# Optimization experiments

Hardware: AMD Instinct MI355X
Metric: run time of the kernel (lower is better)

## Reference

```python
import math
import jax, jax.numpy as jnp
from jax import lax
import numpy as np

D_MODEL = 1024
BATCH = 8
SEQ = 2048
DEPTH = 2

GRID_W = 64
CTX_LEN = 256
HEAD_DIM = 64
ROPE_FREQS_PER_AXIS = HEAD_DIM // 4
ROPE_BASE = 10000.0
EPS = 1e-6
FNET_GROUPS = 8
FNET_GROUP_DIM = 64
FNET_WIDTH = FNET_GROUPS * FNET_GROUP_DIM
RET_HEADS = 4
RET_QK_DIM = HEAD_DIM
RET_V_DIM = 2 * HEAD_DIM
RET_CHUNK = 128
DIFF_HEADS = 4
DIFF_QK_DIM = HEAD_DIM
DIFF_V_DIM = 2 * HEAD_DIM
Q_BLOCK = 128
N_BRANCHES = 3
N_EXPERTS = 16
EC_FACTOR = 2
EXPERT_HIDDEN = 2 * D_MODEL
N_MOD = 6
IN_WIDTHS = (FNET_WIDTH,
             RET_HEADS * RET_QK_DIM, RET_HEADS * RET_QK_DIM, RET_HEADS * RET_V_DIM, RET_HEADS * RET_V_DIM,
             DIFF_HEADS * 2 * DIFF_QK_DIM, DIFF_HEADS * 2 * DIFF_QK_DIM, DIFF_HEADS * DIFF_V_DIM,
             N_BRANCHES * D_MODEL)
IN_WIDTH = sum(IN_WIDTHS)
IN_SPLITS = tuple(int(s) for s in np.cumsum(IN_WIDTHS)[:-1])


def rms_norm(x, gain=None):
    xf = x.astype(jnp.float32)
    y = xf * lax.rsqrt(jnp.mean(xf * xf, axis=-1, keepdims=True) + EPS)
    if gain is not None:
        y = y * gain.astype(jnp.float32)
    return y.astype(x.dtype)


def head_layer_norm(o):
    mu = jnp.mean(o, axis=-1, keepdims=True)
    var = jnp.mean(jnp.square(o - mu), axis=-1, keepdims=True)
    return (o - mu) * lax.rsqrt(var + EPS)


def modulation(cvec, w_mod, b_mod):
    m = jax.nn.silu(cvec) @ w_mod + b_mod
    return jnp.split(m[..., None, :], N_MOD, axis=-1)


def adaln(h, shift, scale):
    return h * (1.0 + scale) + shift


def axial_rope(rows):
    row = jnp.repeat(jnp.arange(rows, dtype=jnp.float32), GRID_W)
    col = jnp.tile(jnp.arange(GRID_W, dtype=jnp.float32), rows)
    inv = ROPE_BASE ** (-jnp.arange(ROPE_FREQS_PER_AXIS, dtype=jnp.float32) / ROPE_FREQS_PER_AXIS)
    ang = jnp.concatenate([row[:, None] * inv, col[:, None] * inv], axis=-1)
    return jnp.cos(ang), jnp.sin(ang)


def apply_rope(x, cos, sin):
    shape = (cos.shape[0],) + (1,) * (x.ndim - 3) + (cos.shape[-1],)
    c = cos.reshape(shape).astype(x.dtype)
    s = sin.reshape(shape).astype(x.dtype)
    x1, x2 = jnp.split(x, 2, axis=-1)
    return jnp.concatenate([x1 * c - x2 * s, x2 * c + x1 * s], axis=-1)


def mixer_inputs(h, w_in, q_gain, k_gain, rope):
    B, N, _ = h.shape
    fo, rq, rk, rv, rg, dq, dk, dv, gates = jnp.split(h @ w_in, IN_SPLITS, axis=-1)
    rq = rq.reshape(B, N, RET_HEADS, RET_QK_DIM) * (RET_QK_DIM ** -0.5)
    rk = rk.reshape(B, N, RET_HEADS, RET_QK_DIM)
    rv = rv.reshape(B, N, RET_HEADS, RET_V_DIM)
    dq = rms_norm(dq.reshape(B, N, DIFF_HEADS, 2, DIFF_QK_DIM), q_gain)
    dk = rms_norm(dk.reshape(B, N, DIFF_HEADS, 2, DIFF_QK_DIM), k_gain)
    dv = dv.reshape(B, N, DIFF_HEADS, DIFF_V_DIM)
    if rope is not None:
        cos, sin = rope
        rq, rk = apply_rope(rq, cos, sin), apply_rope(rk, cos, sin)
        dq, dk = apply_rope(dq, cos, sin), apply_rope(dk, cos, sin)
    return fo, (rq, rk, rv, rg), (dq, dk, dv), gates


def fourier_mix(u):
    B, N, _ = u.shape
    g = u.reshape(B, N, FNET_GROUPS, FNET_GROUP_DIM).astype(jnp.float32)
    f = jnp.fft.fft2(g, axes=(1, 3), norm='ortho').real
    return f.reshape(B, N, FNET_WIDTH).astype(u.dtype)


def retention_scan(q, k, v, log_gamma, state0, include_diag):
    B, N, H, _ = q.shape
    dv = v.shape[-1]
    n_chunks = N // RET_CHUNK

    def to_chunks(t):
        return t.astype(jnp.float32).reshape(B, n_chunks, RET_CHUNK, H, t.shape[-1]).transpose(1, 0, 3, 2, 4)

    qc, kc, vc = to_chunks(q), to_chunks(k), to_chunks(v)
    lg = log_gamma.astype(jnp.float32)
    pos = jnp.arange(RET_CHUNK, dtype=jnp.float32)
    rel = pos[:, None] - pos[None, :]
    keep = (rel >= 0) if include_diag else (rel > 0)
    intra_decay = jnp.where(keep, jnp.exp(lg[:, None, None] * jnp.maximum(rel, 0.0)), 0.0)
    q_decay = jnp.exp(lg[:, None] * (pos + 1.0))[..., None]
    k_decay = jnp.exp(lg[:, None] * (RET_CHUNK - 1.0 - pos))[..., None]
    chunk_decay = jnp.exp(lg * RET_CHUNK)[:, None, None]

    def step(state, blk):
        qb, kb, vb = blk
        scores = jnp.einsum('bhid,bhjd->bhij', qb, kb) * intra_decay
        out = (jnp.einsum('bhij,bhje->bhie', scores, vb)
               + jnp.einsum('bhid,bhde->bhie', qb * q_decay, state))
        state = state * chunk_decay + jnp.einsum('bhjd,bhje->bhde', kb * k_decay, vb)
        return state, out

    state, out = lax.scan(step, state0.astype(jnp.float32), (qc, kc, vc))
    return out.transpose(1, 0, 3, 2, 4).reshape(B, N, H, dv), state


def bidirectional_retention(q, k, v, decays, state_f, state_b):
    out_f, s_f = retention_scan(q, k, v, decays[0], state_f, True)
    out_b, s_b = retention_scan(q[:, ::-1], k[:, ::-1], v[:, ::-1], decays[1], state_b, False)
    return out_f + out_b[:, ::-1], s_f, s_b


def retention_final_states(k, v, decays):
    N = k.shape[1]
    pos = jnp.arange(N, dtype=jnp.float32)
    lg = decays.astype(jnp.float32)
    w_f = jnp.exp(lg[0][None, :] * (N - 1.0 - pos)[:, None])
    w_b = jnp.exp(lg[1][None, :] * pos[:, None])
    kf, vf = k.astype(jnp.float32), v.astype(jnp.float32)
    s_f = jnp.einsum('nh,bnhd,bnhe->bhde', w_f, kf, vf)
    s_b = jnp.einsum('nh,bnhd,bnhe->bhde', w_b, kf, vf)
    return s_f, s_b


def retention_output(o, rg):
    B, N = o.shape[:2]
    return head_layer_norm(o).reshape(B, N, -1).astype(rg.dtype) * jax.nn.silu(rg)


def diff_attention_block(q, k, v, lam):
    s = jnp.einsum('bqhcd,bkhcd->bhcqk', q, k).astype(jnp.float32) * (DIFF_QK_DIM ** -0.5)
    p = jax.nn.softmax(s, axis=-1)
    a = p[:, :, 0] - lam * p[:, :, 1]
    return jnp.einsum('bhqk,bkhe->bqhe', a.astype(v.dtype), v)


def blockwise_diff_attention(q, k, v, lam):
    B, N = q.shape[:2]
    nq = N // Q_BLOCK
    qb = jnp.moveaxis(q.reshape((B, nq, Q_BLOCK) + q.shape[2:]), 1, 0)
    out = lax.map(lambda blk: diff_attention_block(blk, k, v, lam), qb)
    return jnp.moveaxis(out, 0, 1).reshape(B, N, DIFF_HEADS, DIFF_V_DIM)


def diff_output(o, lam_init):
    B, N = o.shape[:2]
    return (rms_norm(o) * (1.0 - lam_init)).reshape(B, N, -1)


def merge_branches(fo, ro, do, gate_logits, w_fo, w_ro, w_do, w_o):
    g_f, g_r, g_d = jnp.split(jax.nn.sigmoid(gate_logits), N_BRANCHES, axis=-1)
    return (g_f * (fo @ w_fo) + g_r * (ro @ w_ro) + g_d * (do @ w_do)) @ w_o


def expert_choice_moe(h, w_router, w_gate, w_up, w_down):
    B, N, D = h.shape
    cap = EC_FACTOR * N // N_EXPERTS
    aff = jax.nn.softmax((h @ w_router).astype(jnp.float32), axis=-1)
    top_w, top_idx = lax.top_k(jnp.swapaxes(aff, 1, 2), cap)
    xs = jax.vmap(lambda hb, ib: hb[ib])(h, top_idx)
    hid = jax.nn.silu(jnp.einsum('becd,edf->becf', xs, w_gate)) * jnp.einsum('becd,edf->becf', xs, w_up)
    ye = jnp.einsum('becf,efd->becd', hid, w_down) * top_w[..., None].astype(h.dtype)
    return jax.vmap(lambda ib, yb: jnp.zeros((N, D), yb.dtype).at[ib.reshape(-1)].add(yb.reshape(-1, D)))(top_idx, ye)


def setup_inputs(seed: int = 0) -> dict:
    key = jax.random.key(seed)
    ks = jax.random.split(key, 24)

    def normal(k, shape, scale):
        return jax.random.normal(k, shape, jnp.float32) * scale

    base_decay = jnp.asarray(np.log(1.0 - 2.0 ** (-5.0 - np.arange(RET_HEADS))), jnp.float32)
    mix_width = FNET_WIDTH
    return {
        'x': normal(ks[0], (BATCH, SEQ, D_MODEL), 1.0),
        'c': normal(ks[1], (BATCH, D_MODEL), 1.0),
        'ctx': normal(ks[2], (BATCH, CTX_LEN, D_MODEL), 1.0),
        'c_ctx': normal(ks[3], (D_MODEL,), 1.0),
        'w_mod': normal(ks[4], (DEPTH, D_MODEL, N_MOD * D_MODEL), 0.5 * D_MODEL ** -0.5),
        'b_mod': normal(ks[5], (DEPTH, N_MOD * D_MODEL), 0.02),
        'g_attn': 1.0 + normal(ks[6], (DEPTH, D_MODEL), 0.02),
        'g_ffn': 1.0 + normal(ks[7], (DEPTH, D_MODEL), 0.02),
        'w_in': normal(ks[8], (DEPTH, D_MODEL, IN_WIDTH), D_MODEL ** -0.5),
        'ret_decay': base_decay * (1.0 + normal(ks[9], (DEPTH, 2, RET_HEADS), 0.05)),
        'diff_qn': 1.0 + normal(ks[10], (DEPTH, DIFF_QK_DIM), 0.02),
        'diff_kn': 1.0 + normal(ks[11], (DEPTH, DIFF_QK_DIM), 0.02),
        'diff_lambda': normal(ks[12], (DEPTH, 4, DIFF_QK_DIM), 0.1),
        'w_fnet_o': normal(ks[13], (DEPTH, mix_width, D_MODEL), mix_width ** -0.5),
        'w_ret_o': normal(ks[14], (DEPTH, RET_HEADS * RET_V_DIM, D_MODEL), (RET_HEADS * RET_V_DIM) ** -0.5),
        'w_diff_o': normal(ks[15], (DEPTH, DIFF_HEADS * DIFF_V_DIM, D_MODEL), (DIFF_HEADS * DIFF_V_DIM) ** -0.5),
        'w_out': normal(ks[16], (DEPTH, D_MODEL, D_MODEL), D_MODEL ** -0.5),
        'w_router': normal(ks[17], (DEPTH, D_MODEL, N_EXPERTS), D_MODEL ** -0.5),
        'w_exp_gate': normal(ks[18], (DEPTH, N_EXPERTS, D_MODEL, EXPERT_HIDDEN), D_MODEL ** -0.5),
        'w_exp_up': normal(ks[19], (DEPTH, N_EXPERTS, D_MODEL, EXPERT_HIDDEN), D_MODEL ** -0.5),
        'w_exp_down': normal(ks[20], (DEPTH, N_EXPERTS, EXPERT_HIDDEN, D_MODEL), EXPERT_HIDDEN ** -0.5),
    }


def reference(x, c, ctx, c_ctx, w_mod, b_mod, g_attn, g_ffn, w_in, ret_decay, diff_qn, diff_kn, diff_lambda,
              w_fnet_o, w_ret_o, w_diff_o, w_out, w_router, w_exp_gate, w_exp_up, w_exp_down):
    B, N, _ = x.shape
    ROWS = N // GRID_W
    rope = axial_rope(ROWS)
    xc = ctx
    zero_state = jnp.zeros((B, RET_HEADS, RET_QK_DIM, RET_V_DIM), jnp.float32)
    for layer in range(DEPTH):
        last = layer == DEPTH - 1
        lam_init = 0.8 - 0.6 * math.exp(-0.3 * layer)
        lq1, lk1, lq2, lk2 = diff_lambda[layer].astype(jnp.float32)
        lam = jnp.exp(jnp.sum(lq1 * lk1)) - jnp.exp(jnp.sum(lq2 * lk2)) + lam_init
        mx = modulation(c, w_mod[layer], b_mod[layer])
        mc = modulation(c_ctx, w_mod[layer], b_mod[layer])
        decays = ret_decay[layer]
        branch_w = (w_fnet_o[layer], w_ret_o[layer], w_diff_o[layer], w_out[layer])
        moe_w = (w_router[layer], w_exp_gate[layer], w_exp_up[layer], w_exp_down[layer])

        hc = adaln(rms_norm(xc, g_attn[layer]), mc[0], mc[1])
        fc, (rqc, rkc, rvc, rgc), (dqc, dkc, dvc), gates_c = mixer_inputs(hc, w_in[layer], diff_qn[layer], diff_kn[layer], None)
        if last:
            s_f, s_b = retention_final_states(rkc, rvc, decays)
        else:
            ro_c, s_f, s_b = bidirectional_retention(rqc, rkc, rvc, decays, zero_state, zero_state)
            do_c = diff_attention_block(dqc, dkc, dvc, lam)
            mix_c = merge_branches(fourier_mix(fc), retention_output(ro_c, rgc), diff_output(do_c, lam_init), gates_c, *branch_w)
            xc_next = xc + mc[2] * mix_c
            h2c = adaln(rms_norm(xc_next, g_ffn[layer]), mc[3], mc[4])
            xc_next = xc_next + mc[5] * expert_choice_moe(h2c, *moe_w)

        h = adaln(rms_norm(x, g_attn[layer]), mx[0], mx[1])
# ... rest of the reference not shown
```

## Files before the change

### kernel.hip

```cpp
#include <hip/hip_runtime.h>
#include <cstdio>
#include <cstdint>

#ifndef PROBE_MASK
#define PROBE_MASK 0
#endif
#ifndef MK_MULTI_LAUNCH
#define MK_MULTI_LAUNCH 0
#endif

#define GAS __attribute__((address_space(1)))
#define LAS __attribute__((address_space(3)))
typedef unsigned short bf16;
typedef short bf16x8 __attribute__((ext_vector_type(8)));
typedef short s16x4 __attribute__((ext_vector_type(4)));
typedef float f32x4 __attribute__((ext_vector_type(4)));
typedef float f32x16 __attribute__((ext_vector_type(16)));
typedef unsigned u32x4 __attribute__((ext_vector_type(4)));
typedef unsigned u32x2 __attribute__((ext_vector_type(2)));
typedef float f32x2_t __attribute__((ext_vector_type(2)));
typedef __bf16 bf16x2_t __attribute__((ext_vector_type(2)));

constexpr int D = 1024, NB = 8, SEQ = 2048, CTX = 256, DEPTH = 2, GRIDW = 64;
constexpr int TC = NB * CTX, TL = NB * SEQ, TA = TC + TL;
constexpr int NPROJ = 6144;
constexpr int C_RQ = 0, C_RK = 256, C_RV = 512, C_RG = 1024, C_DQ = 1536, C_DK = 2048, C_DV = 2560, C_GATE = 3072;
constexpr int INW = 6656;
constexpr int NE = 16, EH = 2048;
constexpr float EPS = 1e-6f;
constexpr float LOG2E = 1.4426950408889634f;

constexpr size_t al(size_t x) { return (x + 0xFFFFFull) & ~0xFFFFFull; }
constexpr size_t WS_CTL = 0, CTL_BYTES = 1u << 20;
constexpr size_t WS_MOD = WS_CTL + CTL_BYTES;
constexpr size_t WS_ROPE = WS_MOD + al((size_t)DEPTH * 9 * 6 * D * 4);
constexpr size_t WS_AFF = WS_ROPE + al((size_t)2 * SEQ * 32 * 4);
constexpr size_t WS_INV = WS_AFF + al((size_t)TA * 16 * 4);
constexpr size_t WS_TOPW = WS_INV + al((size_t)TA * 16 * 4);
constexpr size_t WS_WIN = WS_TOPW + al((size_t)36864 * 4);
constexpr size_t WIN_L = (size_t)7168 * 1024 * 2;
constexpr size_t WS_WFO = WS_WIN + al(2 * WIN_L);
constexpr size_t WMG_ONE = (size_t)1024 * 512 * 2;
constexpr size_t WS_WOUT = WS_WFO + al(6 * WMG_ONE);
constexpr size_t WOUT_L = (size_t)1024 * 1024 * 2;
constexpr size_t WS_WGU = WS_WOUT + al(2 * WOUT_L);
constexpr size_t WGU_E = (size_t)4096 * 1024 * 2;
constexpr size_t WS_WD = WS_WGU + al(16 * WGU_E);
constexpr size_t WD_E = (size_t)1024 * 2048 * 2;
constexpr size_t WS_DFTL = WS_WD + al(16 * WD_E);
constexpr size_t WS_DFTC = WS_DFTL + al((size_t)2048 * 4096 * 2);
constexpr size_t WS_XR = WS_DFTC + al((size_t)256 * 512 * 2);
constexpr size_t WS_HB = WS_XR + al((size_t)TA * D * 4);
constexpr size_t WS_PROJ = WS_HB + al((size_t)TA * D * 2);
constexpr size_t WS_GT = WS_PROJ + al((size_t)TA * NPROJ * 2);
constexpr size_t WS_GTC = WS_GT + al((size_t)4096 * 4096 * 2);
constexpr size_t WS_FO = WS_GTC + al((size_t)4096 * 512 * 2);
constexpr size_t MIX_ONE = (size_t)TA * 512 * 2;
constexpr size_t WS_MIXB = WS_FO + al(3 * MIX_ONE);
constexpr size_t WS_XS = WS_MIXB + al((size_t)TA * D * 2);
constexpr size_t WS_END = WS_XS + al((size_t)36864 * D * 2);
constexpr size_t WS_HID = WS_PROJ;
constexpr size_t WS_YE = WS_XS;
static_assert((size_t)36864 * EH * 2 <= (size_t)TA * NPROJ * 2, "HID overlays PROJ");
static_assert(WS_END <= (size_t)1024 * 1024 * 1024, "workspace map must fit 1 GiB");

constexpr int CW_BAR = 4096;
constexpr int CW_QUEUE = 16384;

constexpr int RING_BYTES = 131072;
constexpr int LDSCTL_OFF = RING_BYTES, MISC_OFF = LDSCTL_OFF + 320;
constexpr int LDS_BYTES = 147456;

#define RLX_AGENT __ATOMIC_RELAXED, __HIP_MEMORY_SCOPE_AGENT
#define LDS_WAIT() asm volatile("s_waitcnt lgkmcnt(0)" ::: "memory")
#define VM_WAIT() asm volatile("s_waitcnt vmcnt(0)" ::: "memory")
__device__ __forceinline__ unsigned f2bf(float f) { unsigned u = __builtin_bit_cast(unsigned, f); return (u + 0x7fffu + ((u >> 16) & 1u)) >> 16; }
__device__ __forceinline__ unsigned pk2(float lo, float hi) { f32x2_t v = {lo, hi}; bf16x2_t b = __builtin_convertvector(v, bf16x2_t); return __builtin_bit_cast(unsigned, b); }
__device__ __forceinline__ float bflo(unsigned w) { return __builtin_bit_cast(float, w << 16); }
__device__ __forceinline__ float bfhi(unsigned w) { return __builtin_bit_cast(float, w & 0xffff0000u); }
__device__ __forceinline__ float bf2f(bf16 h) { return __builtin_bit_cast(float, (unsigned)h << 16); }
__device__ __forceinline__ float wave_sum(float v) {
#pragma unroll
    for (int o = 1; o < 64; o <<= 1) v += __shfl_xor(v, o);
    return v;
}
__device__ __forceinline__ float sigmoidf_(float x) { return __builtin_amdgcn_rcpf(1.0f + __builtin_amdgcn_exp2f(-x * LOG2E)); }
__device__ __forceinline__ float siluf_(float x) { return x * sigmoidf_(x); }

namespace pg8 {
constexpr int BM = 256, BK = 64, HALF = 128, HTB = HALF * BK * 2, STAGE_BYTES = 8 * HTB, NXCD = 8, WGM = 8;
__host__ __device__ __forceinline__ int lds_byte(int r, int c) { const int st = (r >> 4) * 2 + (c >> 5), rr = r & 15, cc = c & 31, ob = rr * 64 + cc * 2; return st * 1024 + (ob ^ (((ob >> 9) & 1) << 5)); }
__host__ __device__ __forceinline__ void stage_rc(int b, int& R, int& C) { const int st = b / 1024, sb = b % 1024, swz = sb ^ (((sb >> 9) & 1) << 5); R = (st >> 1) * 16 + swz / 64; C = (st & 1) * 32 + (swz % 64) / 2; }
__host__ __device__ __forceinline__ int perm32(int rho) { const int n = rho >> 4, i = rho & 15; return 8 * (i >> 2) + 4 * n + (i & 3); }

struct Unit { int pm, pn, tag; const char* A; const char* B; };

__device__ __forceinline__ bool grid_order(long L, int nM, int nN, int& pm, int& pn) {
    const int nwg = nM * nN; if (L >= nwg) return false;
    int wgid = (int)L; { const int q = nwg / NXCD, r = nwg % NXCD, xcd = wgid % NXCD, off = wgid / NXCD; wgid = (xcd < r ? xcd * (q + 1) : r * (q + 1) + (xcd - r) * q) + off; }
    const int nig = WGM * nN, gid = wgid / nig, fm = gid * WGM, gsz = (nM - fm) < WGM ? (nM - fm) : WGM;
    pm = fm + ((wgid % nig) % gsz); pn = (wgid % nig) / gsz; return true;
}

typedef f32x4 Acc[2][2][4][2];
__device__ __forceinline__ void zero_acc(Acc& acc) {
#pragma unroll
    for (int a = 0; a < 2; ++a)
#pragma unroll
        for (int b = 0; b < 2; ++b)
#pragma unroll
            for (int m = 0; m < 4; ++m)
#pragma unroll
                for (int n = 0; n < 2; ++n) acc[a][b][m][n] = (f32x4){0.f, 0.f, 0.f, 0.f};
// ... 141 lines not shown
__device__ __forceinline__ const float* inp(const Frame& F, int i) { return ((const float* const __attribute__((address_space(4)))*)F.karg)[i]; }
#define IN_X 0
#define IN_C 1
#define IN_CTX 2
#define IN_CCTX 3
#define IN_WMOD 4
#define IN_BMOD 5
#define IN_GATTN 6
#define IN_GFFN 7
#define IN_WIN 8
#define IN_RDEC 9
#define IN_QN 10
#define IN_KN 11
#define IN_LAMBDA 12
#define IN_WFO 13
#define IN_WRO 14
#define IN_WDO 15
#define IN_WOUT 16
#define IN_WROUTER 17
#define IN_WEG 18
#define IN_WEU 19
#define IN_WED 20

__device__ __forceinline__ int vec_of_row(int r) { return r < TC ? 8 : (r - TC) / SEQ; }
__device__ __forceinline__ const float* mod_ptr(const Frame& F, int layer, int v, int i) { return (const float*)(F.ws + WS_MOD) + ((size_t)(layer * 9 + v) * 6 + i) * D; }
__device__ __forceinline__ float lam_init_of(int layer) { return layer == 0 ? 0.2f : 0.8f - 0.6f * 0.74081822068171788f; }
__device__ __forceinline__ float lam_of(const Frame& F, int layer) {
    const float* L = inp(F, IN_LAMBDA) + (size_t)layer * 4 * 64; float s1 = 0.f, s2 = 0.f;
    for (int i = 0; i < 64; ++i) { s1 += L[i] * L[64 + i]; s2 += L[128 + i] * L[192 + i]; }
    return __expf(s1) - __expf(s2) + lam_init_of(layer);
}

__device__ __forceinline__ void transpose_item(const float* W, int ldw, int K, int k0, int n0src, bf16* WT, int dst_row0, LAS float* scr, int lane) {
#pragma unroll 8
    for (int i = 0; i < 32; ++i) { const int kk = 2 * i + (lane >> 5); scr[kk * 33 + (lane & 31)] = W[(size_t)(k0 + kk) * ldw + n0src + (lane & 31)]; }
    LDS_WAIT(); asm volatile("" ::: "memory");
    const int c = lane & 7;
#pragma unroll
    for (int j = 0; j < 4; ++j) { const int n = (lane >> 3) + 8 * j; const LAS float* s = scr + (8 * c) * 33 + n;
        u32x4 o; o.x = pk2(s[0 * 33], s[1 * 33]); o.y = pk2(s[2 * 33], s[3 * 33]); o.z = pk2(s[4 * 33], s[5 * 33]); o.w = pk2(s[6 * 33], s[7 * 33]);
        *(u32x4*)(WT + (size_t)(dst_row0 + n) * K + k0 + 8 * c) = o; }
    LDS_WAIT(); asm volatile("" ::: "memory");
}
template <class RowMap>
__device__ __forceinline__ void transpose_matrix(Frame& F, const float* W, int ldw, int csrc, int K, int N, bf16* WT, RowMap map, int& item_base) {
    LAS float* scr = (LAS float*)(F.lds + F.wave * 16384);
    const int gw = F.vcu * 8 + F.wave, NGW = F.G * 8;
    const int nblk = N / 32, nitems = (K / 64) * nblk;
    int start = (gw - item_base % NGW + NGW) % NGW;
    for (int it = start; it < nitems; it += NGW) { const int kb = it / nblk, nb = it % nblk; transpose_item(W, ldw, K, 64 * kb, csrc + 32 * nb, WT, map(32 * nb), scr, F.lane); }
    item_base += nitems;
}
struct MapId { int off; __device__ int operator()(int n) const { return off + n; } };
struct MapGU { int up; __device__ int operator()(int n) const { return (n >> 7) * 256 + up * 128 + (n & 127); } };

__device__ __forceinline__ void convert_expert_weights(Frame& F, int layer) {
    int base = 0;
    for (int e = 0; e < NE; ++e) {
        const float* wg = inp(F, IN_WEG) + ((size_t)layer * NE + e) * D * EH; const float* wu = inp(F, IN_WEU) + ((size_t)layer * NE + e) * D * EH; const float* wd = inp(F, IN_WED) + ((size_t)layer * NE + e) * EH * D;
        bf16* gu = (bf16*)(F.ws + WS_WGU + e * WGU_E); bf16* dn = (bf16*)(F.ws + WS_WD + e * WD_E);
        transpose_matrix(F, wg, EH, 0, D, EH, gu, MapGU{0}, base);
        transpose_matrix(F, wu, EH, 0, D, EH, gu, MapGU{1}, base);
        transpose_matrix(F, wd, D, 0, EH, D, dn, MapId{0}, base);
    }
}

__device__ __forceinline__ void phase_prologue(Frame& F) {
    const int tid = F.tid;
    {
        LAS float* sc = (LAS float*)F.lds;
        LAS float* red = sc + 9 * 1024;
        for (int i = tid; i < 9 * 1024; i += 512) { const int v = i >> 10, k = i & 1023; const float c = v < 8 ? inp(F, IN_C)[v * D + k] : inp(F, IN_CCTX)[k]; sc[i] = siluf_(c); }
        __syncthreads();
        for (int item = F.vcu; item < DEPTH * 96; item += F.G) {
            const int layer = item / 96, cb = item % 96, col = cb * 64 + (tid & 63), kg = tid >> 6;
            const float* w = inp(F, IN_WMOD) + (size_t)layer * D * 6144 + col;
            float a[9];
#pragma unroll
            for (int v = 0; v < 9; ++v) a[v] = 0.f;
#pragma unroll 4
            for (int kk = 0; kk < 128; ++kk) { const int k = kg * 128 + kk; const float wv = w[(size_t)k * 6144];
#pragma unroll
                for (int v = 0; v < 9; ++v) a[v] += sc[v * 1024 + k] * wv; }
#pragma unroll
            for (int v = 0; v < 9; ++v) red[(kg * 64 + (tid & 63)) * 9 + v] = a[v];
            __syncthreads();
            for (int o = tid; o < 64 * 9; o += 512) { const int cc = o / 9, v = o % 9; float s = 0.f;
                for (int g = 0; g < 8; ++g) s += red[(g * 64 + cc) * 9 + v];
                const int colo = cb * 64 + cc;
                ((float*)(F.ws + WS_MOD))[(size_t)(layer * 9 + v) * 6144 + colo] = s + inp(F, IN_BMOD)[layer * 6144 + colo]; }
            __syncthreads();
        }
    }
    {
        const int gt = F.vcu * 512 + tid, NT = F.G * 512;
        float* rc = (float*)(F.ws + WS_ROPE); float* rs = rc + SEQ * 32;
        for (int i = gt; i < SEQ * 32; i += NT) { const int pos = i >> 5, f = i & 31; const float inv = __builtin_amdgcn_exp2f(-(float)(f & 15) * (13.287712379549449f / 16.0f));
            const float p = (f < 16) ? (float)(pos / GRIDW) : (float)(pos % GRIDW); const float ang = p * inv; rc[i] = __builtin_amdgcn_cosf(ang * 0.15915494309189535f); rs[i] = __builtin_amdgcn_sinf(ang * 0.15915494309189535f); }
        LAS float* ct = (LAS float*)F.lds;
        __syncthreads();
        for (int m = tid; m < 2048; m += 512) ct[m] = __builtin_amdgcn_cosf((float)m * (1.0f / 2048.0f));
        __syncthreads();
        bf16* dl = (bf16*)(F.ws + WS_DFTL); const float sl = 0.022097086912079608f;
        for (int i = gt; i < 2048 * 2048; i += NT) {
            const int k = i >> 11, n = i & 2047, m = (k * n) & 2047; const float c = ct[m], s = ct[(m - 512) & 2047];
            dl[(size_t)k * 4096 + n] = (bf16)f2bf(c * sl); dl[(size_t)k * 4096 + 2048 + n] = (bf16)f2bf(-s * sl); }
        bf16* dc = (bf16*)(F.ws + WS_DFTC);
        for (int i = gt; i < 256 * 256; i += NT) { const int k = i >> 8, n = i & 255, m = ((k * n) & 255) * 8; const float c = ct[m], s = ct[(m - 512) & 2047];
            dc[(size_t)k * 512 + n] = (bf16)f2bf(c * 0.0625f); dc[(size_t)k * 512 + 256 + n] = (bf16)f2bf(-s * 0.0625f); }
        for (int layer = 0; layer < DEPTH; ++layer) {
            const float* win = inp(F, IN_WIN) + (size_t)layer * D * INW; bf16* wt = (bf16*)(F.ws + WS_WIN + layer * WIN_L) + (size_t)6144 * 1024;
            for (int i = gt; i < 1024 * 1024; i += NT) { const int k = i & 1023, no = i >> 10, part = no >> 9, g = (no >> 6) & 7, cp = no & 63;
                const float* src = win + (size_t)k * INW + g * 64; float s = 0.f;
                for (int c = 0; c < 64; ++c) { const int m = ((c * cp) & 63) * 32; const float t = part == 0 ? ct[m] : ct[(m - 512) & 2047]; s += src[c] * t; }
                wt[(size_t)no * 1024 + k] = (bf16)f2bf(s * 0.125f); }
        }
        __syncthreads();
    }
    {
        int base = 0;
        for (int layer = 0; layer < DEPTH; ++layer) {
            transpose_matrix(F, inp(F, IN_WIN) + (size_t)layer * D * INW, INW, 512, D, NPROJ, (bf16*)(F.ws + WS_WIN + layer * WIN_L), MapId{0}, base);
            transpose_matrix(F, inp(F, IN_WFO) + (size_t)layer * 512 * D, D, 0, 512, D, (bf16*)(F.ws + WS_WFO + (layer * 3 + 0) * WMG_ONE), MapId{0}, base);
            transpose_matrix(F, inp(F, IN_WRO) + (size_t)layer * 512 * D, D, 0, 512, D, (bf16*)(F.ws + WS_WFO + (layer * 3 + 1) * WMG_ONE), MapId{0}, base);
            transpose_matrix(F, inp(F, IN_WDO) + (size_t)layer * 512 * D, D, 0, 512, D, (bf16*)(F.ws + WS_WFO + (layer * 3 + 2) * WMG_ONE), MapId{0}, base);
            transpose_matrix(F, inp(F, IN_WOUT) + (size_t)layer * D * D, D, 0, D, D, (bf16*)(F.ws + WS_WOUT + layer * WOUT_L), MapId{0}, base);
        }
    }
    convert_expert_weights(F, 0);
}

__device__ __forceinline__ void phase_norm(Frame& F, int layer) {
    const int gw = F.vcu * 8 + F.wave, NGW = F.G * 8, lane = F.lane;
    const bool fin = layer == DEPTH; const int r_lo = (layer >= DEPTH - 1) ? (fin ? TC : 0) : 0;
    float* XR = (float*)(F.ws + WS_XR); const int* INV = (const int*)(F.ws + WS_INV); const bf16* YE = (const bf16*)(F.ws + WS_YE); bf16* HB = (bf16*)(F.ws + WS_HB);
    for (int r = r_lo + gw; r < TA; r += NGW) {
        const int v = vec_of_row(r);
        f32x4 x[4];
        if (layer == 0) { const float* src = r < TC ? inp(F, IN_CTX) + (size_t)r * D : inp(F, IN_X) + (size_t)(r - TC) * D;
#pragma unroll
            for (int j = 0; j < 4; ++j) x[j] = *(const f32x4*)(src + 4 * lane + 256 * j);
        } else {
            const float* src = XR + (size_t)r * D;
#pragma unroll
            for (int j = 0; j < 4; ++j) x[j] = *(const f32x4*)(src + 4 * lane + 256 * j);
            if (!(layer == DEPTH - 1 + 1 && false)) {
                const bool has_moe = !(layer == 1 && r < TC && false);
                if (has_moe) {
                    f32x4 s[4];
#pragma unroll
                    for (int j = 0; j < 4; ++j) s[j] = (f32x4){0.f, 0.f, 0.f, 0.f};
                    const int* inv = INV + (size_t)r * 16;
                    for (int e = 0; e < NE; ++e) { const int slot = __builtin_amdgcn_readfirstlane(inv[e]);
                        if (slot >= 0) { const bf16* y = YE + (size_t)slot * D;
#pragma unroll
                            for (int j = 0; j < 4; ++j) { const u32x2 w = *(const u32x2*)(y + 4 * lane + 256 * j); s[j] += (f32x4){bflo(w.x), bfhi(w.x), bflo(w.y), bfhi(w.y)}; } } }
                    const float* m5 = mod_ptr(F, layer - 1, v, 5);
#pragma unroll
                    for (int j = 0; j < 4; ++j) x[j] += *(const f32x4*)(m5 + 4 * lane + 256 * j) * s[j];
                }
            }
        }
        if (fin) {
#pragma unroll
            for (int j = 0; j < 4; ++j) *(f32x4*)(F.out + (size_t)(r - TC) * D + 4 * lane + 256 * j) = x[j];
            continue;
        }
        if (layer > 0) {
#pragma unroll
            for (int j = 0; j < 4; ++j) *(f32x4*)(XR + (size_t)r * D + 4 * lane + 256 * j) = x[j];
        }
        float ss = 0.f;
#pragma unroll
        for (int j = 0; j < 4; ++j) ss += (x[j].x * x[j].x + x[j].y * x[j].y) + (x[j].z * x[j].z + x[j].w * x[j].w);
        const float rinv = __builtin_amdgcn_rsqf(wave_sum(ss) * (1.0f / D) + EPS);
// ... 113 lines not shown
        const int v = vec_of_row(row_off + u.pm * 256);
        f32x4 mv[2][2];
#pragma unroll
        for (int bj = 0; bj < 2; ++bj)
#pragma unroll
            for (int n = 0; n < 2; ++n) mv[bj][n] = *(const f32x4*)(mod2 + (size_t)v * 6144 + col0 + bj * 128 + n * 16);
#pragma unroll
        for (int ai = 0; ai < 2; ++ai)
#pragma unroll
            for (int m = 0; m < 4; ++m) { const int row = row0 + ai * 128 + m * 16;
                const float* bp = row < TC ? base_ctx + (size_t)row * D : base_lat + (size_t)(row - TC) * D; float* op = XR + (size_t)row * D;
#pragma unroll
                for (int bj = 0; bj < 2; ++bj)
#pragma unroll
                    for (int n = 0; n < 2; ++n) { const int c = col0 + bj * 128 + n * 16; *(f32x4*)(op + c) = *(const f32x4*)(bp + c) + mv[bj][n] * acc[ai][bj][m][n]; } }
        pg8::zero_acc(acc);
    }
};
struct EpiGU {
    static constexpr bool PERM = true;
    bf16* HID;
    __device__ __forceinline__ void operator()(Acc& acc, const Unit& u, int wr, int wc, int fr, int fq) const {
        const int row0 = u.pm * 256 + wr * 64 + fr, col0 = u.pn * 128 + wc * 32 + 8 * fq;
#pragma unroll
        for (int ai = 0; ai < 2; ++ai)
#pragma unroll
            for (int m = 0; m < 4; ++m) { float h[8];
#pragma unroll
                for (int n = 0; n < 2; ++n)
#pragma unroll
                    for (int j = 0; j < 4; ++j) { const float g = acc[ai][0][m][n][j], up = acc[ai][1][m][n][j]; h[4 * n + j] = siluf_(g) * up; }
                u32x4 w; w.x = pk2(h[0], h[1]); w.y = pk2(h[2], h[3]); w.z = pk2(h[4], h[5]); w.w = pk2(h[6], h[7]);
                *(u32x4*)(HID + (size_t)(row0 + ai * 128 + m * 16) * EH + col0) = w; }
        pg8::zero_acc(acc);
    }
};
struct EpiDown {
    static constexpr bool PERM = true;
    bf16* YE; const float* topw;
    __device__ __forceinline__ void operator()(Acc& acc, const Unit& u, int wr, int wc, int fr, int fq) const {
        const int row0 = u.pm * 256 + wr * 64 + fr, col0 = u.pn * 256 + wc * 32 + 8 * fq;
#pragma unroll
        for (int ai = 0; ai < 2; ++ai)
#pragma unroll
            for (int m = 0; m < 4; ++m) { const int row = row0 + ai * 128 + m * 16; const float tw = topw[row];
#pragma unroll
                for (int bj = 0; bj < 2; ++bj) { const f32x4 v0 = acc[ai][bj][m][0] * tw, v1 = acc[ai][bj][m][1] * tw;
                    u32x4 w; w.x = pk2(v0[0], v0[1]); w.y = pk2(v0[2], v0[3]); w.z = pk2(v1[0], v1[1]); w.w = pk2(v1[2], v1[3]);
                    *(u32x4*)(YE + (size_t)row * D + col0 + bj * 128) = w; } }
        pg8::zero_acc(acc);
    }
};

__device__ __forceinline__ void phase_inproj(Frame& F, int layer) {
    const char* HB = (const char*)(F.ws + WS_HB); const char* WT = (const char*)(F.ws + WS_WIN + layer * WIN_L);
    {
        SchedGrid S{TA / 256, NPROJ / 256, F.G, (int)blockIdx.x, HB, WT, (size_t)256 * D * 2, (size_t)256 * D * 2, 0, 0};
        EpiBf16 E{(bf16*)(F.ws + WS_PROJ), NPROJ, C_GATE / 256};
        pg8::gemm_phase(F.lds, F.tid, D, S, E);
    }
    {
        SchedGrid S{4, TA / 256, F.G, (int)blockIdx.x, WT + (size_t)6144 * D * 2, HB, (size_t)256 * D * 2, (size_t)256 * D * 2, 0, 0};
        EpiGT E{(bf16*)(F.ws + WS_GT), (bf16*)(F.ws + WS_GTC)};
        pg8::gemm_phase(F.lds, F.tid, D, S, E);
    }
}

__device__ __forceinline__ void phase_rope(Frame& F, int layer) {
    const int gw = F.vcu * 8 + F.wave, NGW = F.G * 8, lane = F.lane, s = lane & 15, vq = lane >> 4;
    bf16* PROJ = (bf16*)(F.ws + WS_PROJ); const float* rc = (const float*)(F.ws + WS_ROPE); const float* rs = rc + SEQ * 32;
    const float qg0 = inp(F, IN_QN)[layer * 64 + 2 * s], qg1 = inp(F, IN_QN)[layer * 64 + 2 * s + 1], qg2 = inp(F, IN_QN)[layer * 64 + 32 + 2 * s], qg3 = inp(F, IN_QN)[layer * 64 + 33 + 2 * s];
    const float kg0 = inp(F, IN_KN)[layer * 64 + 2 * s], kg1 = inp(F, IN_KN)[layer * 64 + 2 * s + 1], kg2 = inp(F, IN_KN)[layer * 64 + 32 + 2 * s], kg3 = inp(F, IN_KN)[layer * 64 + 33 + 2 * s];
    for (int r = gw; r < TA; r += NGW) {
        const bool lat = r >= TC; const int pos = lat ? (r - TC) % SEQ : 0;
        float c0 = 1.f, c1 = 1.f, s0 = 0.f, s1 = 0.f;
        if (lat) { c0 = rc[pos * 32 + 2 * s]; c1 = rc[pos * 32 + 2 * s + 1]; s0 = rs[pos * 32 + 2 * s]; s1 = rs[pos * 32 + 2 * s + 1]; }
#pragma unroll
        for (int pass = 0; pass < 6; ++pass) {
            const int vi = pass * 4 + vq;
            const int col = vi < 4 ? C_RQ + vi * 64 : vi < 8 ? C_RK + (vi - 4) * 64 : vi < 16 ? C_DQ + (vi - 8) * 64 : C_DK + (vi - 16) * 64;
            bf16* p = PROJ + (size_t)r * NPROJ + col;
            const unsigned wa = *(const unsigned*)(p + 2 * s), wb = *(const unsigned*)(p + 32 + 2 * s);
            float a0 = bflo(wa), a1 = bfhi(wa), b0 = bflo(wb), b1 = bfhi(wb);
            if (vi >= 8) {
                float ss = a0 * a0 + a1 * a1 + b0 * b0 + b1 * b1;
                ss += __shfl_xor(ss, 1); ss += __shfl_xor(ss, 2); ss += __shfl_xor(ss, 4); ss += __shfl_xor(ss, 8);
                const float rinv = __builtin_amdgcn_rsqf(ss * (1.0f / 64.0f) + EPS);
                if (vi < 16) { a0 *= rinv * qg0; a1 *= rinv * qg1; b0 *= rinv * qg2; b1 *= rinv * qg3; }
                else { a0 *= rinv * kg0; a1 *= rinv * kg1; b0 *= rinv * kg2; b1 *= rinv * kg3; }
            } else if (vi < 4) { a0 *= 0.125f; a1 *= 0.125f; b0 *= 0.125f; b1 *= 0.125f; }
            float o0 = a0 * c0 - b0 * s0, o1 = a1 * c1 - b1 * s1, o2 = b0 * c0 + a0 * s0, o3 = b1 * c1 + a1 * s1;
            if (vi >= 8 && vi < 16) { const float k = 0.125f * LOG2E; o0 *= k; o1 *= k; o2 *= k; o3 *= k; }
            *(unsigned*)(p + 2 * s) = pk2(o0, o1); *(unsigned*)(p + 32 + 2 * s) = pk2(o2, o3);
        }
    }
}

namespace att {
constexpr int KPITCH = 144, VPITCH = 320, KC_BYTES = 64 * KPITCH, V_BYTES = 64 * VPITCH, BUF_BYTES = 2 * KC_BYTES + V_BYTES;
constexpr int SCR_OFF = 2 * BUF_BYTES;
constexpr int QW_OFF = SCR_OFF + 8 * 256;
__device__ __forceinline__ int crow(int r, int hi) { return (r & 3) + 8 * (r >> 2) + 4 * hi; }
__device__ __forceinline__ s16x4 vtr(const LAS unsigned char* p) { typedef short v4i16_t __attribute__((ext_vector_type(4))); return __builtin_bit_cast(s16x4, __builtin_amdgcn_ds_read_tr16_b64_v4i16((LAS v4i16_t*)p)); }

struct UnitDesc {
    int mode;
    int qrow0;
    int qpos0;
    int h;
    int krowA, ntA;
    int krowB, ntB;
    int kindB;
    int nseq;
    int outrow0;
    float lgf, lgb;
    float lam, scale_out;
};

__device__ __forceinline__ void unit(const Frame& F, const UnitDesc& u) {
    LAS unsigned char* lds = F.lds;
    const int tid = F.tid, lane = F.lane, wid = F.wave, r32 = lane & 31, hi = lane >> 5;
    const bf16* PROJ = (const bf16*)(F.ws + WS_PROJ);
    const bool diff = u.mode == 0;
    const int comp = diff ? (wid >> 2) : 0;
    const int qoff = diff ? 32 * (wid & 3) : 32 * wid;
    const int kcol = diff ? C_DK + u.h * 128 : C_RK + u.h * 64, vcol = diff ? C_DV + u.h * 128 : C_RV + u.h * 128;
    const int qcol = diff ? C_DQ + u.h * 128 + comp * 64 : C_RQ + u.h * 64;
    const int NT = u.ntA + u.ntB;
    bf16x8 qf[4];
    { const bf16* qp = PROJ + (size_t)(u.qrow0 + qoff + r32) * NPROJ + qcol + 8 * hi;
#pragma unroll
      for (int s = 0; s < 4; ++s) qf[s] = *(const bf16x8*)(qp + 16 * s); }
    f32x16 o[4];
#pragma unroll
    for (int d = 0; d < 4; ++d) o[d] = (f32x16){};
    float lsum = 0.f;
    u32x4 kreg[2], vreg[2];
    auto tile_row = [&](int t) { return t < u.ntA ? u.krowA + 64 * t : u.krowB + 64 * (t - u.ntA); };
    auto load_tile = [&](int t) {
        const int row0 = tile_row(t);
#pragma unroll
        for (int i = 0; i < 2; ++i) { const int cid = tid + 512 * i, key = cid >> 4, c16 = cid & 15;
            vreg[i] = *(const u32x4*)(PROJ + (size_t)(row0 + key) * NPROJ + vcol + c16 * 8);
            if (diff) kreg[i] = *(const u32x4*)(PROJ + (size_t)(row0 + key) * NPROJ + kcol + c16 * 8); }
        if (!diff) { const int key = tid >> 3, c8 = tid & 7; kreg[0] = *(const u32x4*)(PROJ + (size_t)(row0 + key) * NPROJ + kcol + c8 * 8); }
    };
    auto store_tile = [&](int buf) {
        LAS unsigned char* b = lds + buf * BUF_BYTES;
// ... 266 lines not shown
                INV[(size_t)(tokrow0 + i) * 16 + e] = R;
                if (sl >= 0) { TOPW[R] = v[q]; lst[sl] = i; }
            } }
        __syncthreads();
        for (int sidx = wave; sidx < C; sidx += 8) { const int i = lst[sidx];
            const u32x4* src = (const u32x4*)(HB + (size_t)(tokrow0 + i) * D); u32x4* dst = (u32x4*)(XS + (size_t)(slot0 + sidx) * D);
            const u32x4 a = src[lane], bq = src[lane + 64]; dst[lane] = a; dst[lane + 64] = bq; }
        __syncthreads();
    }
}

__device__ __forceinline__ void phase_gateup(Frame& F, int layer) {
    const int RPE = layer == DEPTH - 1 ? 2048 : 2304;
    SchedGrid S{NE * RPE / 256, 4096 / 256, F.G, (int)blockIdx.x, (const char*)(F.ws + WS_XS), (const char*)(F.ws + WS_WGU), (size_t)256 * D * 2, (size_t)256 * D * 2, RPE / 256, WGU_E};
    EpiGU E{(bf16*)(F.ws + WS_HID)};
    pg8::gemm_phase(F.lds, F.tid, D, S, E);
}
__device__ __forceinline__ void phase_down(Frame& F, int layer) {
    const int RPE = layer == DEPTH - 1 ? 2048 : 2304;
    SchedGrid S{NE * RPE / 256, D / 256, F.G, (int)blockIdx.x, (const char*)(F.ws + WS_HID), (const char*)(F.ws + WS_WD), (size_t)256 * EH * 2, (size_t)256 * EH * 2, RPE / 256, WD_E};
    EpiDown E{(bf16*)(F.ws + WS_YE), (const float*)(F.ws + WS_TOPW)};
    pg8::gemm_phase(F.lds, F.tid, EH, S, E);
}

constexpr int NPHASE = 1 + 10 * DEPTH + 1;
__global__ void __launch_bounds__(512, 2) mk_fwd(Args args) {
    extern __shared__ __attribute__((aligned(16))) unsigned char lds_raw[];
    Frame F;
    F.lds = (LAS unsigned char*)lds_raw; F.MISC = (volatile LAS unsigned*)(F.lds + MISC_OFF);
    F.tid = threadIdx.x; F.lane = F.tid & 63; F.wave = __builtin_amdgcn_readfirstlane(F.tid >> 6);
    F.G = gridDim.x; { const int bx = blockIdx.x; F.vcu = (F.G % 8 == 0) ? (bx % 8) * (F.G / 8) + bx / 8 : bx; }
    F.ws = args.ws; F.ctl = (unsigned*)(args.ws + WS_CTL); F.out = args.out;
    for (int u = F.tid; u < (LDS_BYTES - LDSCTL_OFF) / 4; u += 512) ((LAS unsigned*)(F.lds + LDSCTL_OFF))[u] = 0u;
    __syncthreads();
    XcdBarrier bar; bar.bar = F.ctl + CW_BAR; bar.x = 0; bar.st = nullptr;
    const bool multi = (args.ph_hi - args.ph_lo) > 1;
    if (multi) bar = xcd_barrier_post(F.ctl + CW_BAR, F.MISC + 8);
    for (int ph = args.ph_lo; ph < args.ph_hi; ++ph) {
        const int layer = (ph - 1) / 10, k = (ph == 0) ? 10 : (ph == NPHASE - 1) ? 12 : (ph - 1) % 10;
        int reps = 1 + ((PROBE_MASK >> k) & 1);
        if (k == 0 && layer > 0 && (PROBE_MASK & 2048)) reps = 2;
        for (int rep = 0; rep < reps; ++rep) {
            { unsigned long long w = (unsigned long long)args.ws; asm volatile("" : "+s"(w)); F.ws = (unsigned char*)w; F.ctl = (unsigned*)(F.ws + WS_CTL); }
            { unsigned long long kp = (unsigned long long)__builtin_amdgcn_kernarg_segment_ptr(); asm volatile("" : "+s"(kp)); F.karg = (const void __attribute__((address_space(4)))*)kp; }
            { int l = (int)__builtin_amdgcn_mbcnt_hi(~0u, __builtin_amdgcn_mbcnt_lo(~0u, 0u)); asm volatile("" : "+v"(l)); F.lane = l; F.tid = F.wave * 64 + l; }
#ifdef ONLY_PHASE
            if (k != ONLY_PHASE) continue;
#endif
            switch (k) {
                case 10: phase_prologue(F); break;
                case 12: phase_norm(F, DEPTH); break;
                case 0: if (rep == 0) phase_norm(F, layer); if (layer > 0) convert_expert_weights(F, layer); break;
                case 1: phase_inproj(F, layer); break;
                case 2: if (rep == 0) phase_rope(F, layer); break;
                case 3: phase_mixers(F, layer, rep); break;
                case 4: phase_merge(F, layer); break;
                case 5: if (rep == 0) phase_outproj(F, layer); break;
                case 6: phase_norm2(F, layer); break;
                case 7: phase_topk(F, layer); break;
                case 8: phase_gateup(F, layer); break;
                default: phase_down(F, layer); break;
            }
            if (rep + 1 < reps || ph + 1 < args.ph_hi) xcd_barrier(bar);
        }
    }
}

extern "C" void kernel_launch(void* const* d_in, const int* in_sizes, int n_in, void* d_out, int out_size, void* d_ws, size_t ws_size, hipStream_t stream) {
    static int grid = 0;
    if (grid == 0) {
        if (n_in != 21 || out_size != TL * D || ws_size < WS_END) { fprintf(stderr, "kernel_launch: unexpected shapes (n_in %d, out %d, ws %zu need %zu)\n", n_in, out_size, ws_size, (size_t)WS_END); grid = -1; return; }
        int dev = 0, cus = 0, per_cu = 0;
        if (hipGetDevice(&dev) != hipSuccess || hipDeviceGetAttribute(&cus, hipDeviceAttributeMultiprocessorCount, dev) != hipSuccess) { grid = -1; return; }
        if (hipFuncSetAttribute((const void*)mk_fwd, hipFuncAttributeMaxDynamicSharedMemorySize, LDS_BYTES) != hipSuccess) { fprintf(stderr, "kernel_launch: hipFuncSetAttribute failed\n"); grid = -1; return; }
        if (hipOccupancyMaxActiveBlocksPerMultiprocessor(&per_cu, (const void*)mk_fwd, 512, LDS_BYTES) != hipSuccess || per_cu < 1) { fprintf(stderr, "kernel_launch: occupancy query says %d\n", per_cu); per_cu = 1; }
        (void)hipGetLastError();
        grid = cus * (per_cu >= 1 ? 1 : 1);
        if (grid % 8 != 0 || grid <= NDFT_CU) fprintf(stderr, "kernel_launch: unusual grid %d\n", grid);
    }
    if (grid < 0) return;
    (void)hipMemsetAsync((char*)d_ws + WS_CTL, 0, CTL_BYTES, stream);
    Args a{};
    for (int i = 0; i < 21; ++i) a.in[i] = (const float*)d_in[i];
    a.out = (float*)d_out; a.ws = (unsigned char*)d_ws;
#if MK_MULTI_LAUNCH
    for (int ph = 0; ph < NPHASE; ++ph) { a.ph_lo = ph; a.ph_hi = ph + 1; hipLaunchKernelGGL(mk_fwd, dim3(grid), dim3(512), LDS_BYTES, stream, a); }
#else
    a.ph_lo = 0; a.ph_hi = NPHASE;
    void* kargs[] = {&a};
    hipError_t e = hipLaunchCooperativeKernel((const void*)mk_fwd, dim3(grid), dim3(512), kargs, LDS_BYTES, stream);
    if (e != hipSuccess) fprintf(stderr, "kernel_launch: cooperative launch failed: %s (grid %d)\n", hipGetErrorString(e), grid);
#endif
}
```

Before: 3.404 ms.

## Fuse QK-norm and rotary into in-projection GEMM epilogue and merge schedules

Permutes the transposed in-projection weight columns for the Q/K tiles so each wave holds both rotary halves in its accumulators. The epilogue then applies RMS QK-norm, scaling and 2-D rotary before the bf16 store, and the separate rope phase becomes empty. The projection and Fourier-GT GEMMs now share one scheduler, and the last layer skips the context-token projection tiles. This removes a full read-modify-write pass over the projection buffer. In exchange the epilogue is more complex and adds register pressure.

```diff
diff --git a/kernel.hip b/kernel.hip
--- a/kernel.hip
+++ b/kernel.hip
@@ -58,7 +58,9 @@
 constexpr size_t MIX_ONE = (size_t)TA * 512 * 2;
 constexpr size_t WS_MIXB = WS_FO + al(3 * MIX_ONE);
 constexpr size_t WS_XS = WS_MIXB + al((size_t)TA * D * 2);
-constexpr size_t WS_END = WS_XS + al((size_t)36864 * D * 2);
+constexpr size_t WS_LBUF = WS_XS + al((size_t)36864 * D * 2);
+constexpr size_t LBUF_ONE = (size_t)64 * 128 * 4;
+constexpr size_t WS_END = WS_LBUF + al((size_t)32 * 9 * 2 * LBUF_ONE);
 constexpr size_t WS_HID = WS_PROJ;
 constexpr size_t WS_YE = WS_XS;
 static_assert((size_t)36864 * EH * 2 <= (size_t)TA * NPROJ * 2, "HID overlays PROJ");
@@ -306,6 +308,7 @@
     item_base += nitems;
 }
 struct MapId { int off; __device__ int operator()(int n) const { return off + n; } };
+struct MapProj { __device__ int operator()(int n) const { const int tile = n >> 8; const bool qk = tile < 2 || (tile >= 6 && tile < 10); return qk ? (tile << 8) + 128 * ((n >> 5) & 1) + 32 * ((n >> 6) & 3) + (n & 31) : n; } };
 struct MapGU { int up; __device__ int operator()(int n) const { return (n >> 7) * 256 + up * 128 + (n & 127); } };
 
 __device__ __forceinline__ void convert_expert_weights(Frame& F, int layer) {
@@ -374,7 +377,7 @@
     {
         int base = 0;
         for (int layer = 0; layer < DEPTH; ++layer) {
-            transpose_matrix(F, inp(F, IN_WIN) + (size_t)layer * D * INW, INW, 512, D, NPROJ, (bf16*)(F.ws + WS_WIN + layer * WIN_L), MapId{0}, base);
+            transpose_matrix(F, inp(F, IN_WIN) + (size_t)layer * D * INW, INW, 512, D, NPROJ, (bf16*)(F.ws + WS_WIN + layer * WIN_L), MapProj{}, base);
             transpose_matrix(F, inp(F, IN_WFO) + (size_t)layer * 512 * D, D, 0, 512, D, (bf16*)(F.ws + WS_WFO + (layer * 3 + 0) * WMG_ONE), MapId{0}, base);
             transpose_matrix(F, inp(F, IN_WRO) + (size_t)layer * 512 * D, D, 0, 512, D, (bf16*)(F.ws + WS_WFO + (layer * 3 + 1) * WMG_ONE), MapId{0}, base);
             transpose_matrix(F, inp(F, IN_WDO) + (size_t)layer * 512 * D, D, 0, 512, D, (bf16*)(F.ws + WS_WFO + (layer * 3 + 2) * WMG_ONE), MapId{0}, base);
@@ -594,48 +597,67 @@
     }
 };
 
+struct SchedInproj {
+    int G, c, ncc; const char* HB; const char* WT;
+    __device__ __forceinline__ bool next(int i, Unit& u) const {
+        const long L = (long)i * G + c; int pm, pn;
+        if (L < 64 * 28) { pg8::grid_order(L, 64, 28, pm, pn); pm += 8; }
+        else { if (!pg8::grid_order(L - 64 * 28, 8, ncc, pm, pn)) return false; if (ncc == 7) pn = pn < 3 ? pn + 1 : pn + 5; }
+        const size_t tile = (size_t)256 * D * 2;
+        if (pn < 24) { u.pm = pm; u.pn = pn; u.A = HB + pm * tile; u.B = WT + pn * tile; u.tag = (pn < 2 || (pn >= 6 && pn < 10)) ? 2 : (pn >= 12 ? 1 : 0); }
+        else { u.pm = pn - 24; u.pn = pm; u.A = WT + (size_t)(24 + pn - 24) * tile; u.B = HB + pm * tile; u.tag = 3; }
+        return true; }
+};
+struct EpiInproj {
+    static constexpr bool PERM = true;
+    bf16* PROJ; bf16* GT; bf16* GTC; const float* rc; const float* rs; const float* qn; const float* kn;
+    __device__ __forceinline__ void operator()(Acc& acc, const Unit& u, int wr, int wc, int fr, int fq) const {
+        if (u.tag == 3) { EpiGT E{GT, GTC}; E(acc, u, wr, wc, fr, fq); return; }
+        if (u.tag < 2) { EpiBf16 E{PROJ, NPROJ, u.tag == 1 ? 0 : 1000}; E(acc, u, wr, wc, fr, fq); return; }
+        const int tile = u.pn; const bool is_d = tile >= 6, is_q = (tile == 0 || tile == 6 || tile == 7);
+        f32x4 g1[2], g2[2];
+        if (is_d) { const float* G = is_q ? qn : kn;
+#pragma unroll
+            for (int n = 0; n < 2; ++n) { g1[n] = *(const f32x4*)(G + 8 * fq + 4 * n); g2[n] = *(const f32x4*)(G + 32 + 8 * fq + 4 * n); } }
+        const int row0 = u.pm * 256 + wr * 64 + fr; const bool lat = u.pm >= 8;
+#pragma unroll
+        for (int ai = 0; ai < 2; ++ai)
+#pragma unroll
+            for (int m = 0; m < 4; ++m) { const int row = row0 + ai * 128 + m * 16;
+                f32x4 x1[2] = {acc[ai][0][m][0], acc[ai][0][m][1]}, x2[2] = {acc[ai][1][m][0], acc[ai][1][m][1]};
+                if (is_d) {
+                    float ss = 0.f;
+#pragma unroll
+                    for (int n = 0; n < 2; ++n) ss += (x1[n][0] * x1[n][0] + x1[n][1] * x1[n][1]) + (x1[n][2] * x1[n][2] + x1[n][3] * x1[n][3]) + (x2[n][0] * x2[n][0] + x2[n][1] * x2[n][1]) + (x2[n][2] * x2[n][2] + x2[n][3] * x2[n][3]);
+                    ss += __shfl_xor(ss, 16); ss += __shfl_xor(ss, 32);
+                    const float rinv = __builtin_amdgcn_rsqf(ss * (1.0f / 64.0f) + EPS);
+#pragma unroll
+                    for (int n = 0; n < 2; ++n) { x1[n] = x1[n] * rinv * g1[n]; x2[n] = x2[n] * rinv * g2[n]; }
+                } else if (tile == 0) {
+#pragma unroll
+                    for (int n = 0; n < 2; ++n) { x1[n] = x1[n] * 0.125f; x2[n] = x2[n] * 0.125f; }
+                }
+                f32x4 o1[2], o2[2];
+                if (lat) { const int pos = (row - TC) & (SEQ - 1);
+#pragma unroll
+                    for (int n = 0; n < 2; ++n) { const f32x4 c = *(const f32x4*)(rc + pos * 32 + 8 * fq + 4 * n), sn = *(const f32x4*)(rs + pos * 32 + 8 * fq + 4 * n);
+                        o1[n] = x1[n] * c - x2[n] * sn; o2[n] = x2[n] * c + x1[n] * sn; }
+                } else { o1[0] = x1[0]; o1[1] = x1[1]; o2[0] = x2[0]; o2[1] = x2[1]; }
+                if (is_d && is_q) { const float k = 0.125f * LOG2E;
+#pragma unroll
+                    for (int n = 0; n < 2; ++n) { o1[n] = o1[n] * k; o2[n] = o2[n] * k; } }
+                bf16* dst = PROJ + (size_t)row * NPROJ + tile * 256 + 64 * wc + 8 * fq;
+                u32x4 w; w.x = pk2(o1[0][0], o1[0][1]); w.y = pk2(o1[0][2], o1[0][3]); w.z = pk2(o1[1][0], o1[1][1]); w.w = pk2(o1[1][2], o1[1][3]); *(u32x4*)dst = w;
+                w.x = pk2(o2[0][0], o2[0][1]); w.y = pk2(o2[0][2], o2[0][3]); w.z = pk2(o2[1][0], o2[1][1]); w.w = pk2(o2[1][2], o2[1][3]); *(u32x4*)(dst + 32) = w;
+                asm volatile("" ::: "memory"); }
+        pg8::zero_acc(acc);
+    }
+};
 __device__ __forceinline__ void phase_inproj(Frame& F, int layer) {
-    const char* HB = (const char*)(F.ws + WS_HB); const char* WT = (const char*)(F.ws + WS_WIN + layer * WIN_L);
-    {
-        SchedGrid S{TA / 256, NPROJ / 256, F.G, (int)blockIdx.x, HB, WT, (size_t)256 * D * 2, (size_t)256 * D * 2, 0, 0};
-        EpiBf16 E{(bf16*)(F.ws + WS_PROJ), NPROJ, C_GATE / 256};
-        pg8::gemm_phase(F.lds, F.tid, D, S, E);
-    }
-    {
-        SchedGrid S{4, TA / 256, F.G, (int)blockIdx.x, WT + (size_t)6144 * D * 2, HB, (size_t)256 * D * 2, (size_t)256 * D * 2, 0, 0};
-        EpiGT E{(bf16*)(F.ws + WS_GT), (bf16*)(F.ws + WS_GTC)};
-        pg8::gemm_phase(F.lds, F.tid, D, S, E);
-    }
-}
-
-__device__ __forceinline__ void phase_rope(Frame& F, int layer) {
-    const int gw = F.vcu * 8 + F.wave, NGW = F.G * 8, lane = F.lane, s = lane & 15, vq = lane >> 4;
-    bf16* PROJ = (bf16*)(F.ws + WS_PROJ); const float* rc = (const float*)(F.ws + WS_ROPE); const float* rs = rc + SEQ * 32;
-    const float qg0 = inp(F, IN_QN)[layer * 64 + 2 * s], qg1 = inp(F, IN_QN)[layer * 64 + 2 * s + 1], qg2 = inp(F, IN_QN)[layer * 64 + 32 + 2 * s], qg3 = inp(F, IN_QN)[layer * 64 + 33 + 2 * s];
-    const float kg0 = inp(F, IN_KN)[layer * 64 + 2 * s], kg1 = inp(F, IN_KN)[layer * 64 + 2 * s + 1], kg2 = inp(F, IN_KN)[layer * 64 + 32 + 2 * s], kg3 = inp(F, IN_KN)[layer * 64 + 33 + 2 * s];
-    for (int r = gw; r < TA; r += NGW) {
-        const bool lat = r >= TC; const int pos = lat ? (r - TC) % SEQ : 0;
-        float c0 = 1.f, c1 = 1.f, s0 = 0.f, s1 = 0.f;
-        if (lat) { c0 = rc[pos * 32 + 2 * s]; c1 = rc[pos * 32 + 2 * s + 1]; s0 = rs[pos * 32 + 2 * s]; s1 = rs[pos * 32 + 2 * s + 1]; }
-#pragma unroll
-        for (int pass = 0; pass < 6; ++pass) {
-            const int vi = pass * 4 + vq;
-            const int col = vi < 4 ? C_RQ + vi * 64 : vi < 8 ? C_RK + (vi - 4) * 64 : vi < 16 ? C_DQ + (vi - 8) * 64 : C_DK + (vi - 16) * 64;
-            bf16* p = PROJ + (size_t)r * NPROJ + col;
-            const unsigned wa = *(const unsigned*)(p + 2 * s), wb = *(const unsigned*)(p + 32 + 2 * s);
-            float a0 = bflo(wa), a1 = bfhi(wa), b0 = bflo(wb), b1 = bfhi(wb);
-            if (vi >= 8) {
-                float ss = a0 * a0 + a1 * a1 + b0 * b0 + b1 * b1;
-                ss += __shfl_xor(ss, 1); ss += __shfl_xor(ss, 2); ss += __shfl_xor(ss, 4); ss += __shfl_xor(ss, 8);
-                const float rinv = __builtin_amdgcn_rsqf(ss * (1.0f / 64.0f) + EPS);
-                if (vi < 16) { a0 *= rinv * qg0; a1 *= rinv * qg1; b0 *= rinv * qg2; b1 *= rinv * qg3; }
-                else { a0 *= rinv * kg0; a1 *= rinv * kg1; b0 *= rinv * kg2; b1 *= rinv * kg3; }
-            } else if (vi < 4) { a0 *= 0.125f; a1 *= 0.125f; b0 *= 0.125f; b1 *= 0.125f; }
-            float o0 = a0 * c0 - b0 * s0, o1 = a1 * c1 - b1 * s1, o2 = b0 * c0 + a0 * s0, o3 = b1 * c1 + a1 * s1;
-            if (vi >= 8 && vi < 16) { const float k = 0.125f * LOG2E; o0 *= k; o1 *= k; o2 *= k; o3 *= k; }
-            *(unsigned*)(p + 2 * s) = pk2(o0, o1); *(unsigned*)(p + 32 + 2 * s) = pk2(o2, o3);
-        }
-    }
+    const float* rc = (const float*)(F.ws + WS_ROPE);
+    SchedInproj S{F.G, (int)blockIdx.x, layer == DEPTH - 1 ? 7 : 28, (const char*)(F.ws + WS_HB), (const char*)(F.ws + WS_WIN + layer * WIN_L)};
+    EpiInproj E{(bf16*)(F.ws + WS_PROJ), (bf16*)(F.ws + WS_GT), (bf16*)(F.ws + WS_GTC), rc, rc + SEQ * 32, inp(F, IN_QN) + layer * 64, inp(F, IN_KN) + layer * 64};
+    pg8::gemm_phase(F.lds, F.tid, D, S, E);
 }
 
 namespace att {
@@ -1008,7 +1030,7 @@
                 case 12: phase_norm(F, DEPTH); break;
                 case 0: if (rep == 0) phase_norm(F, layer); if (layer > 0) convert_expert_weights(F, layer); break;
                 case 1: phase_inproj(F, layer); break;
-                case 2: if (rep == 0) phase_rope(F, layer); break;
+                case 2: break;
                 case 3: phase_mixers(F, layer, rep); break;
                 case 4: phase_merge(F, layer); break;
                 case 5: if (rep == 0) phase_outproj(F, layer); break;
```

Result: no change. 3.366 ms (-1.1%).
